# Kernel tuning notes

Measured on AMD Instinct MI355X. Metric: run time of the kernel, lower is better.

The kernel has to match this reference:

```python
"""Hybrid decoder layer: macaron half-step SwiGLU FFNs around a Hymba-style parallel-head-group token mixer.

The mixer splits its width between two head groups that read the same normalised input:
  A) LongNet-style dilated sliding-window softmax attention (NoPE, causal), mixing the
     dilation configs (128,1), (512,4), (2048,16) weighted by their softmax denominators;
  B) gated DeltaNet (Qwen3-Next style): short causal conv on q/k/v, L2-normalised q/k,
     per-head decay and beta, chunked delta rule, gated RMSNorm on the output.
Inputs: x (BATCH, SEQ, D_MODEL) float32 plus parameters. Output: (BATCH, SEQ, D_MODEL).
"""
import math
import jax, jax.numpy as jnp
from jax import lax
import numpy as np

D_MODEL = 4096
BATCH = 4
SEQ = 2048
DEPTH = 1

D_FF = 11008
ATTN_HEAD_DIM = 128
N_ATTN_HEADS = D_MODEL // (2 * ATTN_HEAD_DIM)
D_ATTN = N_ATTN_HEADS * ATTN_HEAD_DIM
DILATED_CONFIGS = ((128, 1), (512, 4), (2048, 16))
ATTN_BLOCK = 128
DN_HEAD_DIM = 128
N_DN_HEADS = D_MODEL // (2 * DN_HEAD_DIM)
D_DN = N_DN_HEADS * DN_HEAD_DIM
CONV_WIDTH = 4
CHUNK = 64
D_MIX = D_ATTN + D_DN
IN_SPLITS = (D_ATTN, D_ATTN, D_ATTN, 3 * D_DN, D_DN, N_DN_HEADS, N_DN_HEADS)
D_IN_PROJ = sum(IN_SPLITS)
EPS = 1e-6


def _rmsnorm(x, w):
    xf = x.astype(jnp.float32)
    y = xf * lax.rsqrt(jnp.mean(xf * xf, axis=-1, keepdims=True) + EPS)
    return (y * w.astype(jnp.float32)).astype(x.dtype)


def _swiglu(h, w_gate, w_up, w_down):
    return (jax.nn.silu(h @ w_gate) * (h @ w_up)) @ w_down


def _band_attention(q, k, v, steps):
    """Causal sliding window over a (residue-class) sequence: query l sees keys l-steps..l.
    q,k,v: (G, L, H, Dh). Returns running max m (G,L,H), unnormalised numerator (G,L,H,Dh),
    denominator (G,L,H), all float32 and relative to m."""
    G, L, H, Dh = q.shape
    nb = -(-L // ATTN_BLOCK)
    lp = nb * ATTN_BLOCK
    qb = jnp.pad(q, ((0, 0), (0, lp - L), (0, 0), (0, 0))).reshape(G, nb, ATTN_BLOCK, H, Dh)

    def band(t):
        t = jnp.pad(t, ((0, 0), (ATTN_BLOCK, lp - L), (0, 0), (0, 0)))
        t = t.reshape(G, nb + 1, ATTN_BLOCK, H, Dh)
        return jnp.concatenate([t[:, :-1], t[:, 1:]], axis=2)

    kw, vw = band(k), band(v)
    s = jnp.einsum('gnqhd,gnkhd->gnhqk', qb, kw, preferred_element_type=jnp.float32) * (Dh ** -0.5)
    i = jnp.arange(ATTN_BLOCK)[:, None]
    j = jnp.arange(2 * ATTN_BLOCK)[None, :]
    dist = i + ATTN_BLOCK - j
    kpos = jnp.arange(nb)[:, None, None] * ATTN_BLOCK - ATTN_BLOCK + j
    valid = (dist >= 0) & (dist <= steps) & (kpos >= 0)
    s = jnp.where(valid[:, None], s, -jnp.inf)
    m = jnp.max(s, axis=-1, keepdims=True)
    p = jnp.exp(s - m)
    den = jnp.sum(p, axis=-1)
    num = jnp.einsum('gnhqk,gnkhd->gnqhd', p, vw.astype(jnp.float32))
    m = m[..., 0].transpose(0, 1, 3, 2).reshape(G, lp, H)[:, :L]
    den = den.transpose(0, 1, 3, 2).reshape(G, lp, H)[:, :L]
    num = num.reshape(G, lp, H, Dh)[:, :L]
    return m, num, den


def _dilated_attention(q, k, v):
    """q,k,v: (B,S,H,Dh). Query t attends t, t-d, ..., t-window for each (window,d);
    keys gathered by stride via residue classes t = l*d + r; configs merged by denominators."""
    B, S, H, Dh = q.shape
    ms, nums, dens = [], [], []
    for window, d in DILATED_CONFIGS:
        L = S // d

        def to_res(t):
            return t.reshape(B, L, d, H, Dh).transpose(0, 2, 1, 3, 4).reshape(B * d, L, H, Dh)

        def from_res(t):
            rest = t.shape[2:]
            return jnp.swapaxes(t.reshape(B, d, L, *rest), 1, 2).reshape(B, S, *rest)

        m, num, den = _band_attention(to_res(q), to_res(k), to_res(v), window // d)
        ms.append(from_res(m)); nums.append(from_res(num)); dens.append(from_res(den))
    m_all = jnp.stack(ms)
    w = jnp.exp(m_all - jnp.max(m_all, axis=0, keepdims=True))
    num = jnp.sum(w[..., None] * jnp.stack(nums), axis=0)
    den = jnp.sum(w * jnp.stack(dens), axis=0)
    return num / den[..., None]


def _causal_conv(x, w):
    """Depthwise causal conv. x: (B,S,C), w: (CONV_WIDTH, C)."""
    S = x.shape[1]
    xp = jnp.pad(x, ((0, 0), (CONV_WIDTH - 1, 0), (0, 0)))
    return sum(w[i] * xp[:, i:i + S] for i in range(CONV_WIDTH))


def _gated_delta_rule(q, k, v, g, beta):
    """Chunked gated delta rule. q,k: (B,S,H,Dk), v: (B,S,H,Dv), g (log decay), beta: (B,S,H).
    S_t = a_t (I - b_t k_t k_t^T) S_{t-1} + b_t k_t v_t^T,  o_t = S_t^T q_t."""
    B, S, H, Dk = q.shape
    Dv = v.shape[-1]
    N = S // CHUNK

    def chunks(t):
        return jnp.swapaxes(t.reshape(B, N, CHUNK, H, *t.shape[3:]), 2, 3)

    q, k, v, g, beta = (chunks(t.astype(jnp.float32)) for t in (q, k, v, g, beta))
    gc = jnp.cumsum(g, axis=-1)
    idx = jnp.arange(CHUNK)
    incl = idx[:, None] >= idx[None, :]
    strict = idx[:, None] > idx[None, :]
    decay = jnp.exp(jnp.where(incl, gc[..., :, None] - gc[..., None, :], -jnp.inf))
    kb = k * beta[..., None]
    kk = jnp.einsum('bnhid,bnhjd->bnhij', kb, k)
    a = jnp.where(strict, kk * decay, 0.0) + jnp.eye(CHUNK, dtype=jnp.float32)
    rhs = jnp.concatenate([kb * jnp.exp(gc)[..., None], v * beta[..., None]], axis=-1)
    sol = lax.linalg.triangular_solve(a, rhs, left_side=True, lower=True, unit_diagonal=True)
    w_c, u_c = sol[..., :Dk], sol[..., Dk:]
    qk = jnp.einsum('bnhid,bnhjd->bnhij', q, k) * decay
    q_dec = q * jnp.exp(gc)[..., None]
    k_dec = k * jnp.exp(gc[..., -1:] - gc)[..., None]
    g_last = jnp.exp(gc[..., -1])

    def step(state, xs):
        wc, uc, qkc, qdc, kdc, glc = xs
        v_new = uc - jnp.einsum('bhcd,bhdv->bhcv', wc, state)
        o = jnp.einsum('bhcd,bhdv->bhcv', qdc, state) + jnp.einsum('bhij,bhjv->bhiv', qkc, v_new)
        state = state * glc[..., None, None] + jnp.einsum('bhcd,bhcv->bhdv', kdc, v_new)
        return state, o

    xs = tuple(jnp.moveaxis(t, 1, 0) for t in (w_c, u_c, qk, q_dec, k_dec, g_last))
    state0 = jnp.zeros((B, H, Dk, Dv), jnp.float32)
    _, o = lax.scan(step, state0, xs)
    return o.transpose(1, 0, 3, 2, 4).reshape(B, S, H, Dv)


def _hybrid_mixer(h, w_in, conv_w, a_log, dt_bias, dn_norm, w_out):
    B, S, _ = h.shape
    proj = h @ w_in
    cuts = [int(c) for c in np.cumsum(IN_SPLITS)[:-1]]
    aq, ak, av, dqkv, dz, db, da = jnp.split(proj, cuts, axis=-1)
    heads_a = lambda t: t.reshape(B, S, N_ATTN_HEADS, ATTN_HEAD_DIM)
    attn = _dilated_attention(heads_a(aq), heads_a(ak), heads_a(av))
    attn = attn.reshape(B, S, D_ATTN).astype(h.dtype)
    dqkv = jax.nn.silu(_causal_conv(dqkv, conv_w))
    dq, dk, dv = jnp.split(dqkv, 3, axis=-1)
    heads_b = lambda t: t.reshape(B, S, N_DN_HEADS, DN_HEAD_DIM).astype(jnp.float32)
    dq, dk, dv = heads_b(dq), heads_b(dk), heads_b(dv)
    l2 = lambda t: t * lax.rsqrt(jnp.sum(t * t, axis=-1, keepdims=True) + EPS)
    dq = l2(dq) * (DN_HEAD_DIM ** -0.5)
    dk = l2(dk)
    beta = jax.nn.sigmoid(db.astype(jnp.float32))
    g = -jnp.exp(a_log.astype(jnp.float32)) * jax.nn.softplus(da.astype(jnp.float32) + dt_bias.astype(jnp.float32))
    o = _gated_delta_rule(dq, dk, dv, g, beta)
    o = o * lax.rsqrt(jnp.mean(o * o, axis=-1, keepdims=True) + EPS) * dn_norm.astype(jnp.float32)
    o = o * jax.nn.silu(heads_b(dz))
    dn = o.reshape(B, S, D_DN).astype(h.dtype)
    return jnp.concatenate([attn, dn], axis=-1) @ w_out


def setup_inputs(seed: int = 0) -> dict:
    key = jax.random.key(seed)
    ks = jax.random.split(key, 20)
    f32 = jnp.float32
    nrm = lambda k, shape, fan_in: jax.random.normal(k, shape, f32) * fan_in ** -0.5
    gain = lambda k, n: 1.0 + 0.05 * jax.random.normal(k, (n,), f32)
    dt = jnp.exp(jax.random.uniform(ks[9], (N_DN_HEADS,), f32, math.log(1e-3), math.log(1e-1)))
    return {
        "x": jax.random.normal(ks[0], (BATCH, SEQ, D_MODEL), f32),
        "ffn1_norm": gain(ks[1], D_MODEL),
        "ffn1_w_gate": nrm(ks[2], (D_MODEL, D_FF), D_MODEL),
        "ffn1_w_up": nrm(ks[3], (D_MODEL, D_FF), D_MODEL),
        "ffn1_w_down": nrm(ks[4], (D_FF, D_MODEL), D_FF),
        "mix_norm": gain(ks[5], D_MODEL),
        "w_in": nrm(ks[6], (D_MODEL, D_IN_PROJ), D_MODEL),
        "conv_w": nrm(ks[7], (CONV_WIDTH, 3 * D_DN), CONV_WIDTH),
        "a_log": jnp.log(jax.random.uniform(ks[8], (N_DN_HEADS,), f32, 1.0, 16.0)),
        "dt_bias": dt + jnp.log(-jnp.expm1(-dt)),
        "dn_norm": gain(ks[10], DN_HEAD_DIM),
        "w_out": nrm(ks[11], (D_MIX, D_MODEL), D_MIX),
        "ffn2_norm": gain(ks[12], D_MODEL),
        "ffn2_w_gate": nrm(ks[13], (D_MODEL, D_FF), D_MODEL),
        "ffn2_w_up": nrm(ks[14], (D_MODEL, D_FF), D_MODEL),
        "ffn2_w_down": nrm(ks[15], (D_FF, D_MODEL), D_FF),
        "final_norm": gain(ks[16], D_MODEL),
    }


def reference(x, ffn1_norm, ffn1_w_gate, ffn1_w_up, ffn1_w_down, mix_norm, w_in, conv_w,
              a_log, dt_bias, dn_norm, w_out, ffn2_norm, ffn2_w_gate, ffn2_w_up, ffn2_w_down,
              final_norm):
    h = x
    for _ in range(DEPTH):
        h = h + 0.5 * _swiglu(_rmsnorm(h, ffn1_norm), ffn1_w_gate, ffn1_w_up, ffn1_w_down)
        h = h + _hybrid_mixer(_rmsnorm(h, mix_norm), w_in, conv_w, a_log, dt_bias, dn_norm, w_out)
        h = h + 0.5 * _swiglu(_rmsnorm(h, ffn2_norm), ffn2_w_gate, ffn2_w_up, ffn2_w_down)
    return _rmsnorm(h, final_norm)
```

## Files before the change

### kernel.hip

```cpp
#include <hip/hip_runtime.h>
#include <cstdio>
#include <cstdint>

#ifndef ONE_LAUNCH
#define ONE_LAUNCH 1
#endif
#ifndef PROBE_X
#define PROBE_X 0
#endif
#ifndef PROBE_RESETQ
#define PROBE_RESETQ 0
#endif
#ifndef PROBE_REP
#define PROBE_REP -1
#endif

constexpr int M = 8192, SEQ = 2048, D = 4096, FF = 11008, NPROJ = 14368, NPROJ_MAIN = 14336, NH = 16, HD = 128;
constexpr int PJ_Q = 0, PJ_K = 2048, PJ_V = 4096, PJ_DQKV = 6144, PJ_DZ = 12288;
constexpr int LDD = D + 64, LDF = FF + 64, LDP = NPROJ_MAIN + 64;
constexpr float FIXS = 16777216.0f;
constexpr float EPS = 1e-6f;

__device__ __forceinline__ int fresh_lane() { int l; asm volatile("v_mbcnt_lo_u32_b32 %0, -1, 0\n\tv_mbcnt_hi_u32_b32 %0, -1, %0" : "=v"(l)); return l; }

namespace pg8 {
#define PG8_LAS __attribute__((address_space(3)))
typedef unsigned short bf16_t;
typedef short bf16x8 __attribute__((ext_vector_type(8)));
typedef float f32x4 __attribute__((ext_vector_type(4)));
typedef unsigned u32x4 __attribute__((ext_vector_type(4)));
constexpr int BM = 256, BK = 64, HALF = 128, HTB = HALF * BK * 2  , STAGE_BYTES = 8 * HTB, NXCD = 8, WGM = 8;

__host__ __device__ __forceinline__ int lds_byte(int r, int c) { const int st = (r >> 4) * 2 + (c >> 5), rr = r & 15, cc = c & 31, ob = rr * 64 + cc * 2; return st * 1024 + (ob ^ (((ob >> 9) & 1) << 5)); }
__host__ __device__ __forceinline__ void stage_rc(int b, int& R, int& C) { const int st = b / 1024, sb = b % 1024, swz = sb ^ (((sb >> 9) & 1) << 5); R = (st >> 1) * 16 + swz / 64; C = (st & 1) * 32 + (swz % 64) / 2; }
__host__ __device__ __forceinline__ int perm32(int rho) { const int n = rho >> 4, i = rho & 15; return 8 * (i >> 2) + 4 * n + (i & 3); }

struct Unit { int pm, pn; };
struct Gemm { const bf16_t* A; const bf16_t* Bt; int M, N, K, lda, ldb; };

struct StaticOrder {
    int nM, nN, nwg, G, c;
    __host__ __device__ void init(int M, int N, int G_, int c_) { nM = M / BM; nN = N / BM; nwg = nM * nN; G = G_; c = c_; }
    __host__ __device__ bool next(int i, Unit& u) const {
        const long L = (long)i * G + c; if (L >= nwg) return false;
        int wgid = (int)L; { const int q = nwg / NXCD, r = nwg % NXCD, xcd = wgid % NXCD, off = wgid / NXCD; wgid = (xcd < r ? xcd * (q + 1) : r * (q + 1) + (xcd - r) * q) + off; }
        const int nig = WGM * nN, gid = wgid / nig, fm = gid * WGM, gsz = (nM - fm) < WGM ? (nM - fm) : WGM;
        u.pm = fm + ((wgid % nig) % gsz); u.pn = (wgid % nig) / gsz; return true;
    }
    __device__ __forceinline__ void a_ready(const Unit&) const {}
    __device__ __forceinline__ void done(const Unit&) const {}
};

__device__ __forceinline__ unsigned cvt_pk_bf16(float lo, float hi) { unsigned r; asm volatile("v_cvt_pk_bf16_f32 %0, %1, %2" : "=v"(r) : "v"(lo), "v"(hi)); return r; }
typedef float f32x2 __attribute__((ext_vector_type(2)));

__device__ __forceinline__ float rstd_of(const unsigned long long* ssq, int row) {
    const unsigned long long q = ssq[row];
    const float s = (float)q * (1.0f / FIXS);
    return rsqrtf(s * (1.0f / (float)D) + EPS);
}
__device__ __forceinline__ float silu_f(float x) { return x * __builtin_amdgcn_rcpf(1.0f + __expf(-x)); }

struct EpiGateUp {
    static constexpr bool PERM = true, AFTER_DRAIN = false;
// ... 167 lines not shown
            PG8_BAR; PG8_WAIT_L(0); PG8_MMA(0, 1, At, B1); PG8_BAR;
            PG8_LDA(At, 1, 1); PG8_STAGE(PG8_SA(1, 0), a3, voffA);
            PG8_BAR; PG8_WAIT_L(0); PG8_MMA(1, 0, At, B0); PG8_BAR; PG8_SCHED;
            PG8_STAGE_NT(PG8_SB(1, 1), b3 + hstepB, voffB);
            PG8_WAIT_V(6); PG8_BAR; PG8_MMA(1, 1, At, B1); PG8_BAR;
            }
        }
        if constexpr (ALIGN_EPI) { if (wr == 0) PG8_BAR; }
        if constexpr (!Epi::AFTER_DRAIN) { E(acc, cur, wr, wc, fr, fq); S.done(cur); }
        if (!has_next) break;
#pragma unroll
        for (int a = 0; a < 2; ++a)
#pragma unroll
            for (int b = 0; b < 2; ++b)
#pragma unroll
                for (int m = 0; m < 4; ++m)
#pragma unroll
                    for (int n = 0; n < 2; ++n) acc[a][b][m][n] = (f32x4){0.f, 0.f, 0.f, 0.f};
        cur = nxt; cA = nA; cB = nB; ++ui;
        if constexpr (ALIGN_EPI) { if (wr == 1) PG8_BAR; }
    }
    PG8_WAIT_V(0);
    if constexpr (!ALIGN_EPI) { if (wr == 0) PG8_BAR; }
    PG8_BAR;
    if constexpr (Epi::AFTER_DRAIN) { E.fused(acc, cur, wr, wc, fr, fq, lds, wid, lane); S.done(cur); }
#undef PG8_SA
#undef PG8_SB
#undef PG8_STAGE
#undef PG8_STAGE_NT
#undef PG8_LDA
#undef PG8_LDB
#undef PG8_MMA
#undef PG8_WAIT_V
#undef PG8_WAIT_L
#undef PG8_BAR
#undef PG8_SCHED
}
}

constexpr size_t MiB = 1u << 20;
constexpr size_t WS_CTL = 0, CTL_ZERO_BYTES = 1 * MiB;
constexpr size_t WS_SSQ = 256 * 1024;
constexpr size_t WS_BETA = 2 * MiB, WS_G = WS_BETA + 512 * 1024, WS_GL = 3 * MiB;
constexpr size_t WS_WGU1 = 4 * MiB, WS_WD1 = WS_WGU1 + 176 * MiB, WS_WIN = WS_WD1 + 88 * MiB, WS_WOUT = WS_WIN + 115 * MiB, WS_WGU2 = WS_WOUT + 33 * MiB, WS_WD2 = WS_WGU2 + 176 * MiB;
constexpr size_t WS_XB = WS_WD2 + 88 * MiB;
constexpr size_t WS_ACT = WS_XB + 66 * MiB;
constexpr size_t WS_PROJ = WS_ACT + 174 * MiB;
constexpr size_t WS_CONCAT = WS_PROJ + 226 * MiB;
constexpr size_t WS_QN = WS_CONCAT + 66 * MiB, WS_KN = WS_QN + 32 * MiB, WS_VN = WS_KN + 32 * MiB;
constexpr size_t WS_ORAW = WS_VN + 32 * MiB;
constexpr size_t WS_END = WS_ORAW + 64 * MiB;
static_assert((size_t)2048 * 59904 <= 174 * MiB && (size_t)2 * FF * LDD * 2 <= 176 * MiB && (size_t)D * LDF * 2 <= 88 * MiB && (size_t)NPROJ * LDD * 2 <= 115 * MiB && (size_t)D * LDD * 2 <= 33 * MiB && (size_t)M * LDD * 2 <= 66 * MiB && (size_t)M * LDF * 2 <= 174 * MiB && (size_t)M * LDP * 2 <= 226 * MiB, "d_ws map");
constexpr int CW_BAR = 4096;
constexpr int CW_TQ = 8192 + 64, CW_DONE = 8192 + 128;
constexpr int CW_AQ = 8192;

constexpr int RING_BYTES = 131072;
constexpr int P0_SCR_BYTES = 8 * 64 * 65 * 4;
constexpr int LDSCTL_OFF = 163328, MISC_OFF = LDSCTL_OFF + 320;
constexpr int LDS_BYTES = 163840;
static_assert(P0_SCR_BYTES <= LDSCTL_OFF && MISC_OFF + 128 <= LDS_BYTES, "LDS map");

#define GAS __attribute__((address_space(1)))
#define LAS __attribute__((address_space(3)))
typedef unsigned short bf16;
typedef float f32x4 __attribute__((ext_vector_type(4)));
typedef float f32x2 __attribute__((ext_vector_type(2)));
typedef float f32x16 __attribute__((ext_vector_type(16)));
typedef unsigned u32x4 __attribute__((ext_vector_type(4)));
typedef unsigned u32x2 __attribute__((ext_vector_type(2)));
typedef short bf16x8 __attribute__((ext_vector_type(8)));
constexpr int NWAVES = 8;

__device__ __forceinline__ unsigned pk2(float lo, float hi) { return pg8::cvt_pk_bf16(lo, hi); }
__device__ __forceinline__ float bf_lo(unsigned w) { return __uint_as_float(w << 16); }
__device__ __forceinline__ float bf_hi(unsigned w) { return __uint_as_float(w & 0xffff0000u); }
__device__ __forceinline__ float bf2f(bf16 v) { return __uint_as_float(((unsigned)v) << 16); }
__device__ __forceinline__ float wave_sum(float v) {
#pragma unroll
    for (int o = 1; o < 64; o <<= 1) v += __shfl_xor(v, o);
    return v;
}
__device__ __forceinline__ float wave_max(float v) {
#pragma unroll
    for (int o = 1; o < 64; o <<= 1) v = fmaxf(v, __shfl_xor(v, o));
    return v;
}

#define XB_TMO      128
#define XB_XCNT(j)  (256  + 64 * (j))
#define XB_XSUB(j)  (1280 + 64 * (j))
#define XB_XGEN(j)  (2304 + 64 * (j))
#define XB_TOP      3328
#define XB_TOPGEN   3392
#define XCD_BAR_WORDS 3456
#define XB_SPIN_CAP (1u << 18)

__device__ __forceinline__ unsigned xb_ld(unsigned* p)              { return __hip_atomic_load(p, __ATOMIC_RELAXED, __HIP_MEMORY_SCOPE_AGENT); }
__device__ __forceinline__ unsigned xb_add(unsigned* p, unsigned v) { return __hip_atomic_fetch_add(p, v, __ATOMIC_RELAXED, __HIP_MEMORY_SCOPE_AGENT); }
__device__ __forceinline__ unsigned xb_xcc_id() { return (unsigned)__builtin_amdgcn_s_getreg((3 << 11) | 20) & 0xFu; }
#define XB_SPIN(cond, bar) do { unsigned _sp = 0; while (cond) { __builtin_amdgcn_s_sleep(1); \
    if ((++_sp & 255u) == 0u) { if (xb_ld(&(bar)[XB_TMO])) break; if (_sp > XB_SPIN_CAP) { atomicAdd(&(bar)[XB_TMO], 1u); break; } } } } while (0)

struct XcdBarrier {
    unsigned* bar; unsigned x;
    volatile LAS unsigned* st;
    int w;
// ... 89 lines not shown
#pragma unroll
    for (int r = 0; r < 16; ++r) sacc[r] += sacc2[r];
    float tmax = -1e30f;
    const int dbase = lq - k0 - 4 * hh;
#pragma unroll
    for (int r = 0; r < 16; ++r) { const unsigned dd = (unsigned)(dbase - ((r & 3) + 8 * (r >> 2)));
        const float sv = dd <= 128u ? sacc[r] * SC : -INFINITY; sacc[r] = sv; tmax = fmaxf(tmax, sv); }
    tmax = fmaxf(tmax, __shfl_xor(tmax, 32));
    const float mnew = fmaxf(mrun, tmax);
    const float alpha = __builtin_amdgcn_exp2f(mrun - mnew);
#pragma unroll
    for (int dt = 0; dt < 4; ++dt)
#pragma unroll
        for (int r = 0; r < 16; ++r) oacc[dt][r] *= alpha;
    float psum = 0.f;
#pragma unroll
    for (int r = 0; r < 16; ++r) { const float p = __builtin_amdgcn_exp2f(sacc[r] - mnew); sacc[r] = p; psum += p; }
    psum += __shfl_xor(psum, 32);
    lrun = lrun * alpha + psum; mrun = mnew;
    const bf16x8 pf0 = pack_step(sacc, 0), pf1 = pack_step(sacc, 1);
#pragma unroll
    for (int dt = 0; dt < 4; ++dt) {
        const LAS unsigned char* vp = vb + troff + dt * 64;
        const v4i16_t a0 = tr16(vp), a1 = tr16(vp + 8 * 320), a2 = tr16(vp + 16 * 320), a3 = tr16(vp + 24 * 320);
        const bf16x8 A0 = __builtin_shufflevector(a0, a1, 0, 1, 2, 3, 4, 5, 6, 7), A1 = __builtin_shufflevector(a2, a3, 0, 1, 2, 3, 4, 5, 6, 7);
        oacc[dt] = __builtin_amdgcn_mfma_f32_32x32x16_bf16(A0, pf0, oacc[dt], 0, 0, 0);
        oacc[dt] = __builtin_amdgcn_mfma_f32_32x32x16_bf16(A1, pf1, oacc[dt], 0, 0, 0);
    }
}
__device__ __forceinline__ void attn_wg(const bf16* PROJ, bf16* CONCAT, int wu, LAS unsigned char* L, int tid, int lane, int wave) {
    const int half = wu & 1, bh = (wu >> 1) & 63, blk = 3 - (wu >> 7), h = bh & 15, b = bh >> 4;
    const int rho = 4 * (wave & 3) + 2 * half + (wave >> 2);
    const int i = lane & 31, hh = lane >> 5, l0 = blk * 32;
    const int tq = 16 * (l0 + i) + rho;
    const size_t rowbase = (size_t)b * SEQ;
    bf16x8 qf[8];
    { const bf16* qp = PROJ + (rowbase + tq) * LDP + PJ_Q + h * HD + 8 * hh;
#pragma unroll
      for (int s = 0; s < 8; ++s) qf[s] = *(const bf16x8*)(qp + 16 * s); }
    f32x16 oacc[4];
#pragma unroll
    for (int dt = 0; dt < 4; ++dt)
#pragma unroll
        for (int r = 0; r < 16; ++r) oacc[dt][r] = 0.f;
    float mrun = -1e30f, lrun = 0.f;
    const int g16 = lane >> 4, i16 = lane & 15;
    const int troff = (4 * (g16 >> 1) + (i16 >> 2)) * 320 + (16 * (g16 & 1) + 4 * (i16 & 3)) * 2;
    const bf16* kbase = PROJ + rowbase * LDP + PJ_K + h * HD;
    const bf16* vbase = PROJ + rowbase * LDP + PJ_V + h * HD;
    constexpr int TILE = ATT_VS_BYTES;
    __syncthreads();
    { const int kA = 512 * blk - 128 > 0 ? 512 * blk - 128 : 0, nt = (512 * blk + 511 - kA) / 32 + 1;
      const int row = tid >> 4, ch = tid & 15, lq = tq;
      const bf16* kp = kbase + 8 * ch; const bf16* vp = vbase + 8 * ch;
      LAS unsigned char* kw = L + row * 272 + 16 * ch; LAS unsigned char* vw = L + ATT_KS_BYTES + row * 320 + 16 * ch;
      u32x4 k0r, v0r, k1r, v1r;
#define ATT_LDA(KR, VR, J) do { int tok_ = kA + 32 * (J) + row; tok_ = tok_ < SEQ - 1 ? tok_ : SEQ - 1; KR = *(const u32x4*)(kp + (size_t)tok_ * LDP); VR = *(const u32x4*)(vp + (size_t)tok_ * LDP); } while (0)
#define ATT_STA(KR, VR, P) do { *(LAS u32x4*)(kw + (P) * TILE) = KR; *(LAS u32x4*)(vw + (P) * TILE) = VR; } while (0)
      ATT_LDA(k0r, v0r, 0); ATT_LDA(k1r, v1r, 1);
      ATT_STA(k0r, v0r, 0);
      __syncthreads();
      for (int j = 0; j < nt; j += 2) {
          if (j + 2 < nt) ATT_LDA(k0r, v0r, j + 2);
          att_tile(L, L + ATT_KS_BYTES, kA + 32 * j, lq, i, hh, troff, qf, oacc, mrun, lrun);
          ATT_STA(k1r, v1r, 1);
          __syncthreads();
          if (j + 3 < nt) ATT_LDA(k1r, v1r, j + 3);
          att_tile(L + TILE, L + TILE + ATT_KS_BYTES, kA + 32 * (j + 1), lq, i, hh, troff, qf, oacc, mrun, lrun);
          if (j + 2 < nt) ATT_STA(k0r, v0r, 0);
          __syncthreads();
      }
#undef ATT_LDA
#undef ATT_STA
    }
    { const int kB = 4 * l0 - 128 > 0 ? 4 * l0 - 128 : 0, nt = (4 * l0 + 127 - kB) / 32 + 1;
      const int grp = wave >> 2, tg = tid & 255, row = tg >> 3, ch = 2 * (tg & 7), rd = rho & 3, lq = 4 * (l0 + i) + (rho >> 2);
      LAS unsigned char* gb = L + grp * 2 * TILE;
      u32x4 kr0, kr1, vr0, vr1;
      { int tok = ((kB + row) << 2) + rd; tok = tok < SEQ - 1 ? tok : SEQ - 1; const bf16* kp = kbase + (size_t)tok * LDP + 8 * ch; const bf16* vp = vbase + (size_t)tok * LDP + 8 * ch;
        kr0 = *(const u32x4*)kp; kr1 = *(const u32x4*)(kp + 8); vr0 = *(const u32x4*)vp; vr1 = *(const u32x4*)(vp + 8); }
      { LAS u32x4* kd = (LAS u32x4*)(gb + row * 272 + 16 * ch); kd[0] = kr0; kd[1] = kr1; LAS u32x4* vd = (LAS u32x4*)(gb + ATT_KS_BYTES + row * 320 + 16 * ch); vd[0] = vr0; vd[1] = vr1; }
      __syncthreads();
      for (int j = 0; j < nt; ++j) {
          const bool more = j + 1 < nt;
          if (more) { int tok = ((kB + 32 * (j + 1) + row) << 2) + rd; tok = tok < SEQ - 1 ? tok : SEQ - 1; const bf16* kp = kbase + (size_t)tok * LDP + 8 * ch; const bf16* vp = vbase + (size_t)tok * LDP + 8 * ch;
              kr0 = *(const u32x4*)kp; kr1 = *(const u32x4*)(kp + 8); vr0 = *(const u32x4*)vp; vr1 = *(const u32x4*)(vp + 8); }
          const LAS unsigned char* tb = gb + (j & 1) * TILE;
          att_tile(tb, tb + ATT_KS_BYTES, kB + 32 * j, lq, i, hh, troff, qf, oacc, mrun, lrun);
          if (more) { LAS unsigned char* nb = gb + ((j + 1) & 1) * TILE; LAS u32x4* kd = (LAS u32x4*)(nb + row * 272 + 16 * ch); kd[0] = kr0; kd[1] = kr1;
              LAS u32x4* vd = (LAS u32x4*)(nb + ATT_KS_BYTES + row * 320 + 16 * ch); vd[0] = vr0; vd[1] = vr1; }
          __syncthreads();
      } }
    { const int kC = l0 - 128 > 0 ? l0 - 128 : 0, nt = (l0 + 31 - kC) / 32 + 1, lq = l0 + i;
      LAS unsigned char* wb = L + wave * TILE;
      u32x4 kst[8], vst[8];
#define ATT_LOADC(K0) do { _Pragma("unroll") for (int jj_ = 0; jj_ < 8; ++jj_) { int tok_ = (((K0) + 4 * jj_ + g16) << 4) + rho; tok_ = tok_ < SEQ - 1 ? tok_ : SEQ - 1; \
        kst[jj_] = *(const u32x4*)(kbase + (size_t)tok_ * LDP + 8 * i16); vst[jj_] = *(const u32x4*)(vbase + (size_t)tok_ * LDP + 8 * i16); } } while (0)
      for (int j = 0; j < nt; ++j) {
          ATT_LOADC(kC + 32 * j);
#pragma unroll
          for (int jj = 0; jj < 8; ++jj) { *(LAS u32x4*)(wb + (4 * jj + g16) * 272 + i16 * 16) = kst[jj]; *(LAS u32x4*)(wb + ATT_KS_BYTES + (4 * jj + g16) * 320 + i16 * 16) = vst[jj]; }
          att_tile(wb, wb + ATT_KS_BYTES, kC + 32 * j, lq, i, hh, troff, qf, oacc, mrun, lrun);
      }
#undef ATT_LOADC
    }
    const float inv = 1.0f / lrun;
    bf16* op = CONCAT + (rowbase + tq) * LDD + h * HD + 4 * hh;
#pragma unroll
    for (int dt = 0; dt < 4; ++dt)
#pragma unroll
        for (int g = 0; g < 4; ++g) { u32x2 w; w.x = cvtpk_c(oacc[dt][4 * g] * inv, oacc[dt][4 * g + 1] * inv); w.y = cvtpk_c(oacc[dt][4 * g + 2] * inv, oacc[dt][4 * g + 3] * inv);
            *(u32x2*)(op + 32 * dt + 8 * g) = w; }
}

constexpr int DN_NW = 0, DN_QD = 16896, DN_QK = 33792, DN_KDT = 42496, DN_BLK = 59904;
constexpr int CL_KS = 0, CL_QS = 17408, CL_KT = 34816, CL_VT = 53248, CL_AS = 71680, CL_TW = 89088, CL_TU = 98304, CL_TB = 107520, CL_QK = 116736, CL_TT = 125440, CL_A10 = 128000, CL_GC = 130560, CL_END = 131072;
static_assert(CL_END <= LDSCTL_OFF && 2 * DN_BLK <= LDSCTL_OFF, "DeltaNet LDS maps");
__device__ __forceinline__ int crow16(int reg, int hh) { return (reg & 3) + 8 * (reg >> 2) + 4 * hh; }
__device__ __forceinline__ bf16x8 ld_perm(const LAS unsigned char* p) {
    const v4i16_t lo = *(const LAS v4i16_t*)p, hi = *(const LAS v4i16_t*)(p + 16); return __builtin_shufflevector(lo, hi, 0, 1, 2, 3, 4, 5, 6, 7); }

__device__ __forceinline__ void dn_chunk_local(int unit, const bf16* PROJ, const float* conv_w, const float* GLOG, const float* BETA, unsigned char* blocks, float* Ubuf, float* GL,
                                               LAS unsigned char* L, int tid, int lane, int wave) {
    asm volatile("" : "+v"(tid), "+v"(lane), "+s"(wave));
    const int n = unit & 31, bh = unit >> 5, h = bh & 15, b = bh >> 4, hh = lane >> 5;
    const int m0 = b * SEQ + 64 * n;
    unsigned char* blk = blocks + (size_t)unit * DN_BLK;
// ... 253 lines not shown
    extern __shared__ __attribute__((aligned(16))) unsigned char lds[];
    LAS unsigned char* L = (LAS unsigned char*)lds;
    volatile LAS unsigned* MISC = (volatile LAS unsigned*)(L + MISC_OFF);
    const int wave = __builtin_amdgcn_readfirstlane((int)threadIdx.x >> 6);
    int lane = fresh_lane(), tid = wave * 64 + lane;
#define REFRESH_IDS() do { lane = fresh_lane(); tid = wave * 64 + lane; } while (0)
    const int G = gridDim.x; const int bx = blockIdx.x; const int vcu = (G % 8 == 0) ? (bx % 8) * (G / 8) + bx / 8 : bx;
    const int gw = vcu * NWAVES + wave, NGW = G * NWAVES;
    unsigned char* ws = args.ws;
    unsigned* ctl = (unsigned*)(ws + WS_CTL);
    const float* x = args.in[0];
    float* out = args.out;
    unsigned long long* ssq = (unsigned long long*)(ws + WS_SSQ);
    float* BETA = (float*)(ws + WS_BETA); float* GLOG = (float*)(ws + WS_G);
    bf16* Wgu1 = (bf16*)(ws + WS_WGU1); bf16* Wd1 = (bf16*)(ws + WS_WD1); bf16* Win = (bf16*)(ws + WS_WIN); bf16* Wout = (bf16*)(ws + WS_WOUT);
    bf16* Wgu2 = (bf16*)(ws + WS_WGU2); bf16* Wd2 = (bf16*)(ws + WS_WD2);
    bf16* XB = (bf16*)(ws + WS_XB); bf16* ACT = (bf16*)(ws + WS_ACT); bf16* PROJ = (bf16*)(ws + WS_PROJ); bf16* CONCAT = (bf16*)(ws + WS_CONCAT);
    unsigned char* DNB = ws + WS_ACT; float* UBUF = (float*)(ws + WS_QN); float* GLAST = (float*)(ws + WS_GL); float* ORAW = (float*)(ws + WS_ORAW);

    for (int u = tid; u < (LDS_BYTES - LDSCTL_OFF) / 4; u += NWAVES * 64) ((LAS unsigned*)(L + LDSCTL_OFF))[u] = 0u;
    __syncthreads();
    XcdBarrier bar; bar.bar = ctl + CW_BAR; bar.x = 0; bar.st = nullptr; bar.w = wave;
#if ONE_LAUNCH
    bar = xcd_barrier_post(ctl + CW_BAR, MISC + 8); bar.w = wave;
#define GRID_BAR() xcd_barrier(bar)
#else
#define GRID_BAR() do { } while (0)
#endif
    const int lo = args.ph_lo, hi = args.ph_hi;
#define IN(k) (lo <= (k) && (k) < hi)
#define BOTH(k) (IN(k) && IN((k) + 1))

    constexpr int T_GU = (D / 64) * (FF / 64), T_DN = (FF / 64) * (D / 64), NT_IN = (NPROJ + 63) / 64, T_IN = (D / 64) * NT_IN, T_OUT = (D / 64) * (D / 64);
    constexpr int NITEMS = 4 * T_GU + 2 * T_DN + T_IN + T_OUT, NI0 = 2 * T_GU + T_DN + T_IN, NCB = (NITEMS - NI0) / 64;
    static_assert((NITEMS - NI0) % 64 == 0, "deferred conversion tiles come in whole batches");
#define P0T_SET(x, pw_, pg_, pt_, pk_, pn_, pkk_, pnn_, pld_, pb_, po_) do { x##W = (pw_); x##G = (pg_); x##T = (pt_); x##K = (pk_); x##N = (pn_); x##k0 = (pkk_); x##n0 = (pnn_); x##ld = (pld_); x##blk = (pb_); x##off = (po_); } while (0)
#define P0T_RESOLVE(x, item) do { int r_ = (item); \
            if (r_ < 2 * T_GU) { const int wh_ = r_ / T_GU; r_ -= wh_ * T_GU; P0T_SET(x, args.in[2 + wh_], args.in[1], Wgu1, D, FF, 64 * (r_ / (FF / 64)), 64 * (r_ % (FF / 64)), LDD, 256, 128 * wh_); break; } r_ -= 2 * T_GU; \
            if (r_ < T_DN) { P0T_SET(x, args.in[4], nullptr, Wd1, FF, D, 64 * (r_ / (D / 64)), 64 * (r_ % (D / 64)), LDF, 128, 0); break; } r_ -= T_DN; \
            if (r_ < T_IN) { P0T_SET(x, args.in[6], args.in[5], Win, D, NPROJ, 64 * (r_ / NT_IN), 64 * (r_ % NT_IN), LDD, 128, 0); break; } r_ -= T_IN; \
            if (r_ < T_OUT) { P0T_SET(x, args.in[11], nullptr, Wout, D, D, 64 * (r_ / (D / 64)), 64 * (r_ % (D / 64)), LDD, 128, 0); break; } r_ -= T_OUT; \
            if (r_ < 2 * T_GU) { const int wh_ = r_ / T_GU; r_ -= wh_ * T_GU; P0T_SET(x, args.in[13 + wh_], args.in[12], Wgu2, D, FF, 64 * (r_ / (FF / 64)), 64 * (r_ % (FF / 64)), LDD, 256, 128 * wh_); break; } r_ -= 2 * T_GU; \
            P0T_SET(x, args.in[15], nullptr, Wd2, FF, D, 64 * (r_ / (D / 64)), 64 * (r_ % (D / 64)), LDF, 128, 0); } while (0)
#define P0_RUN(first, end, stride) do { if ((first) < (end)) { \
            f32x4 va[16], vb[16]; P0T_DECL(a); P0T_DECL(b); \
            P0T_RESOLVE(a, (first)); p0_load(aW, aN, ak0, an0, lane, va); \
            for (int it = (first); it < (end); it += 2 * (stride)) {             \
                const bool hb = it + (stride) < (end); if (hb) { P0T_RESOLVE(b, it + (stride)); p0_load(bW, bN, bk0, bn0, lane, vb); } \
                p0_finish(aT, aG, aN, ak0, an0, ald, ablk, aoff, lane, va, scr); \
                if (!hb) break; \
                const bool ha = it + 2 * (stride) < (end); if (ha) { P0T_RESOLVE(a, it + 2 * (stride)); p0_load(aW, aN, ak0, an0, lane, va); } \
                p0_finish(bT, bG, bN, bk0, bn0, bld, bblk, boff, lane, vb, scr); \
            } } } while (0)
    constexpr int NTD = NITEMS - NI0;
#define TAIL_FILL(k) do { REFRESH_IDS(); __syncthreads(); \
        if (tid == 0) __hip_atomic_fetch_add(ctl + CW_DONE + 64 * (k), 1u, __ATOMIC_RELAXED, __HIP_MEMORY_SCOPE_AGENT); \
        LAS float* scr = (LAS float*)(L + wave * (64 * 65 * 4)); \
        for (;;) { unsigned d_ = 0u, t_ = 0u; \
            if (lane == 0) { d_ = __hip_atomic_load(ctl + CW_DONE + 64 * (k), __ATOMIC_RELAXED, __HIP_MEMORY_SCOPE_AGENT); if (d_ < (unsigned)G) t_ = __hip_atomic_fetch_add(ctl + CW_TQ, 1u, __ATOMIC_RELAXED, __HIP_MEMORY_SCOPE_AGENT); } \
            d_ = (unsigned)__builtin_amdgcn_readfirstlane((int)d_); t_ = (unsigned)__builtin_amdgcn_readfirstlane((int)t_); \
            if (d_ >= (unsigned)G || t_ >= (unsigned)NTD) break; \
            f32x4 va[16]; P0T_DECL(a); P0T_RESOLVE(a, NI0 + (int)t_); p0_load(aW, aN, ak0, an0, lane, va); p0_finish(aT, aG, aN, ak0, an0, ald, ablk, aoff, lane, va, scr); } } while (0)
    if (IN(0)) {
        REFRESH_IDS();
        LAS float* scr = (LAS float*)(L + wave * (64 * 65 * 4));
        P0_RUN(gw, NI0, NGW);
        for (int row = gw; row < M; row += NGW) {
            const f32x4* xr = (const f32x4*)(x + (size_t)row * D) + lane; float s = 0.f;
#pragma unroll
            for (int j = 0; j < 16; ++j) { const f32x4 v = xr[64 * j]; s += (v[0] * v[0] + v[1] * v[1]) + (v[2] * v[2] + v[3] * v[3]);
                u32x2 o; o.x = pk2(v[0], v[1]); o.y = pk2(v[2], v[3]); *(u32x2*)(XB + (size_t)row * LDD + 4 * lane + 256 * j) = o; }
            s = wave_sum(s);
            if (lane == 0) ssq[row] = (unsigned long long)(s * FIXS);
        }
        if (BOTH(0)) GRID_BAR();
    }

    if (IN(1)) {
        REFRESH_IDS();
        pg8::Gemm g{XB, Wgu1, M, 2 * FF, D, LDD, LDD}; pg8::StaticOrder S; S.init(M, 2 * FF, G, bx);
        pg8::EpiGateUp E{ACT, ssq};
        pg8::gemm_phase<pg8::EpiGateUp, pg8::StaticOrder, true, true>(L, g, S, E, wave);
        TAIL_FILL(1);
        if (BOTH(1)) GRID_BAR();
    }
    if (IN(2)) {
        REFRESH_IDS();
        pg8::Gemm g{ACT, Wd1, M, D, FF, LDF, LDF}; pg8::StaticOrder S; S.init(M, D, G, bx);
        pg8::EpiResid<true> E{x, out, XB, ssq + M, 0.5f};
        pg8::gemm_phase<pg8::EpiResid<true>, pg8::StaticOrder, true, true>(L, g, S, E, wave);
        TAIL_FILL(2);
        if (BOTH(2)) GRID_BAR();
    }
    if (IN(3)) {
        REFRESH_IDS();
        {
            for (int rt = bx; rt < M / 32; rt += G) {
                const int r = lane & 31, hh = lane >> 5;
                const bf16* ap = XB + (size_t)(32 * rt + r) * LDD + wave * 512 + 8 * hh;
                const bf16* bp = Win + (size_t)(NPROJ_MAIN + r) * LDD + wave * 512 + 8 * hh;
                f32x16 acc; for (int i = 0; i < 16; ++i) acc[i] = 0.f;
#pragma unroll 8
                for (int kk = 0; kk < 32; ++kk) { const bf16x8 a = *(const bf16x8*)(ap + 16 * kk), b = *(const bf16x8*)(bp + 16 * kk);
                    acc = __builtin_amdgcn_mfma_f32_32x32x16_bf16(a, b, acc, 0, 0, 0); }
                LAS float* red = (LAS float*)L;
                __syncthreads();
#pragma unroll
                for (int i = 0; i < 16; ++i) red[(wave * 64 + lane) * 16 + i] = acc[i];
                __syncthreads();
#pragma unroll
                for (int q = 0; q < 2; ++q) { const int idx = tid + 512 * q, ln = idx >> 4, reg = idx & 15; float s = 0.f;
#pragma unroll
                    for (int w = 0; w < 8; ++w) s += red[(w * 64 + ln) * 16 + reg];
                    const int col = ln & 31, rowi = (reg & 3) + 8 * (reg >> 2) + 4 * (ln >> 5), row = 32 * rt + rowi;
                    const float val = s * pg8::rstd_of(ssq + M, row);
                    if (col < 16) BETA[row * 16 + col] = 1.0f / (1.0f + __expf(-val));
                    else { const int h = col - 16; const float z = val + args.in[9][h]; const float sp = fmaxf(z, 0.f) + log1pf(__expf(-fabsf(z)));
                        GLOG[row * 16 + h] = -__expf(args.in[8][h]) * sp; } }
            }
            __syncthreads();
        }
        pg8::Gemm g{XB, Win, M, NPROJ_MAIN, D, LDD, LDD}; pg8::StaticOrder S; S.init(M, NPROJ_MAIN, G, bx);
        pg8::EpiProj E{PROJ, ssq + M};
        pg8::gemm_phase<pg8::EpiProj, pg8::StaticOrder, true, true>(L, g, S, E, wave);
        TAIL_FILL(3);
        if (BOTH(3)) GRID_BAR();
    }
    if (IN(4)) {
        REFRESH_IDS();
        for (int unit = vcu; unit < 2048; unit += G) dn_chunk_local(unit, PROJ, args.in[7], GLOG, BETA, DNB, UBUF, GLAST, L, tid, lane, wave);
        TAIL_FILL(4);
        if (BOTH(4)) GRID_BAR();
    }
    if (IN(5)) {
        REFRESH_IDS();
        if (vcu < 64) { dn_scan(vcu, DNB, UBUF, GLAST, ORAW, L, tid, lane, wave);
            REFRESH_IDS(); dn_gate_rows(vcu, ORAW, PROJ, args.in[10], CONCAT, lane, wave); REFRESH_IDS(); }
        { LAS float* scr = (LAS float*)(L + wave * (64 * 65 * 4));
          for (;;) {
            __syncthreads();
            if (tid == 0) { MISC[16] = __hip_atomic_fetch_add(ctl + CW_AQ, 1u, __ATOMIC_RELAXED, __HIP_MEMORY_SCOPE_AGENT); MISC[17] = __hip_atomic_fetch_add(ctl + CW_TQ, 64u, __ATOMIC_RELAXED, __HIP_MEMORY_SCOPE_AGENT); }
            __syncthreads();
            const unsigned qa = (unsigned)__builtin_amdgcn_readfirstlane((int)MISC[16]); unsigned qc = (unsigned)__builtin_amdgcn_readfirstlane((int)MISC[17]); if (qa >= 512u && qc >= (unsigned)NTD) break;
            REFRESH_IDS();
            if (qa < 512u) attn_wg(PROJ, CONCAT, (int)qa, L, tid, lane, wave);
            if (qc < (unsigned)NTD) {
                __syncthreads(); REFRESH_IDS(); asm volatile("" : "+s"(qc));
#define CV_T(k) (NI0 + ((int)qc + wave + 8 * (k) < NTD ? (int)qc + wave + 8 * (k) : NTD - 1))
                f32x4 va[16], vb[16]; P0T_DECL(a); P0T_DECL(b);
#define CV_LA(k) do { P0T_RESOLVE(a, CV_T(k)); p0_load(aW, aN, ak0, an0, lane, va); } while (0)
#define CV_LB(k) do { P0T_RESOLVE(b, CV_T(k)); p0_load(bW, bN, bk0, bn0, lane, vb); } while (0)
#define CV_FA() p0_finish(aT, aG, aN, ak0, an0, ald, ablk, aoff, lane, va, scr)
#define CV_FB() p0_finish(bT, bG, bN, bk0, bn0, bld, bblk, boff, lane, vb, scr)
                CV_LA(0); CV_LB(1); CV_FA(); CV_LA(2); CV_FB(); CV_LB(3); CV_FA(); CV_LA(4); CV_FB(); CV_LB(5); CV_FA(); CV_LA(6); CV_FB(); CV_LB(7); CV_FA(); CV_FB();
#undef CV_LA
#undef CV_LB
#undef CV_FA
#undef CV_FB
#undef CV_T
            }
          } }
        if (BOTH(5)) GRID_BAR();
    }
    if (IN(7)) {
        REFRESH_IDS();
        pg8::Gemm g{CONCAT, Wout, M, D, D, LDD, LDD}; pg8::StaticOrder S; S.init(M, D, G, bx);
        pg8::EpiResid<true> E{out, out, XB, ssq + 2 * M, 1.0f};
        pg8::gemm_phase<pg8::EpiResid<true>, pg8::StaticOrder, true, true>(L, g, S, E, wave);
        if (BOTH(7)) GRID_BAR();
    }
    if (IN(8)) {
        REFRESH_IDS();
        pg8::Gemm g{XB, Wgu2, M, 2 * FF, D, LDD, LDD}; pg8::StaticOrder S; S.init(M, 2 * FF, G, bx);
        pg8::EpiGateUp E{ACT, ssq + 2 * M};
        pg8::gemm_phase<pg8::EpiGateUp, pg8::StaticOrder, true, true>(L, g, S, E, wave);
        if (BOTH(8)) GRID_BAR();
    }
    if (IN(9)) {
        REFRESH_IDS();
        pg8::Gemm g{ACT, Wd2, M, D, FF, LDF, LDF}; pg8::StaticOrder S; S.init(M, D, G, bx);
        pg8::EpiResid<true, false> E{out, out, XB, ssq + 3 * M, 0.5f};
        pg8::gemm_phase<pg8::EpiResid<true, false>, pg8::StaticOrder, true, true>(L, g, S, E, wave);
        if (BOTH(9)) GRID_BAR();
    }
    if (IN(10)) {
        REFRESH_IDS();
        const float* fn = args.in[16];
        for (int row = gw; row < M; row += NGW) {
            const float rs = pg8::rstd_of(ssq + 3 * M, row);
            const u32x4* hr = (const u32x4*)(XB + (size_t)row * LDD) + lane; f32x4* orow = (f32x4*)(out + (size_t)row * D) + 2 * lane; const f32x4* gp = (const f32x4*)fn + 2 * lane;
#pragma unroll
            for (int j = 0; j < 8; ++j) { const u32x4 hv = hr[64 * j]; const f32x4 g0 = gp[128 * j], g1 = gp[128 * j + 1];
                f32x4 o0, o1; o0[0] = bf_lo(hv.x) * rs * g0[0]; o0[1] = bf_hi(hv.x) * rs * g0[1]; o0[2] = bf_lo(hv.y) * rs * g0[2]; o0[3] = bf_hi(hv.y) * rs * g0[3];
                o1[0] = bf_lo(hv.z) * rs * g1[0]; o1[1] = bf_hi(hv.z) * rs * g1[1]; o1[2] = bf_lo(hv.w) * rs * g1[2]; o1[3] = bf_hi(hv.w) * rs * g1[3];
                orow[128 * j] = o0; orow[128 * j + 1] = o1; }
        }
    }
#if PROBE_X
    if (IN(11)) {
        pg8::Gemm g{XB, Wgu1, M, 2 * FF, D, LDD, LDD}; pg8::StaticOrder S; S.init(M, 2 * FF, G, bx);
        pg8::EpiNull E{(float*)(ws + WS_ORAW)};
        pg8::gemm_phase<pg8::EpiNull, pg8::StaticOrder, true, true>(L, g, S, E, wave);
    }
    if (IN(12)) {
        pg8::Gemm g{XB, Wgu1, M, 2 * FF, D, LDD, LDD}; pg8::MaskOrder S; S.init(M, 2 * FF, G, bx); S.mm = 1; S.mn = 1;
        pg8::EpiNull E{(float*)(ws + WS_ORAW)};
        pg8::gemm_phase<pg8::EpiNull, pg8::MaskOrder, true, true>(L, g, S, E, wave);
    }
    if (IN(13)) {
        pg8::Gemm g{XB, Wgu1, M, 2 * FF, D, LDD, LDD}; pg8::StaticOrder S; S.init(M, 2 * FF, G, bx);
        pg8::EpiGateUp E{ACT, ssq};
        pg8::gemm_phase<pg8::EpiGateUp, pg8::StaticOrder, true, true>(L, g, S, E, wave);
    }
    if (IN(14)) {
        pg8::Gemm g{ACT, Wd1, M, D, FF, LDF, LDF}; pg8::StaticOrder S; S.init(M, D, G, bx);
        pg8::EpiNull E{(float*)(ws + WS_ORAW)};
        pg8::gemm_phase<pg8::EpiNull, pg8::StaticOrder, true, true>(L, g, S, E, wave);
    }
#endif
#undef TAIL_FILL
#undef P0_RUN
#undef P0T_RESOLVE
#undef P0T_SET
#undef IN
#undef BOTH
}

extern "C" void kernel_launch(void* const* d_in, const int* in_sizes, int n_in, void* d_out, int out_size, void* d_ws, size_t ws_size, hipStream_t stream) {
    static int grid = 0;
    if (grid == 0) {
        if (n_in != 17 || in_sizes[0] != M * D || out_size != M * D || ws_size < WS_END) { fprintf(stderr, "kernel_launch: unexpected shapes (n_in %d, in0 %d, out %d, ws %zu < %zu); nothing launched\n", n_in, n_in > 0 ? in_sizes[0] : -1, out_size, ws_size, (size_t)WS_END); grid = -1; return; }
        int dev = 0, cus = 0, per_cu = 0;
        if (hipGetDevice(&dev) != hipSuccess || hipDeviceGetAttribute(&cus, hipDeviceAttributeMultiprocessorCount, dev) != hipSuccess) { fprintf(stderr, "kernel_launch: device query failed\n"); grid = -1; return; }
        if (hipFuncSetAttribute((const void*)fwd, hipFuncAttributeMaxDynamicSharedMemorySize, LDS_BYTES) != hipSuccess) { fprintf(stderr, "kernel_launch: hipFuncSetAttribute failed\n"); grid = -1; return; }
        if (hipOccupancyMaxActiveBlocksPerMultiprocessor(&per_cu, (const void*)fwd, NWAVES * 64, LDS_BYTES) != hipSuccess || per_cu < 1) fprintf(stderr, "kernel_launch: note: occupancy query reports %d workgroups per CU\n", per_cu);
        (void)hipGetLastError();
        grid = cus;
    }
    if (grid < 0) return;
    if (hipMemsetAsync((char*)d_ws + WS_CTL, 0, CTL_ZERO_BYTES, stream) != hipSuccess) { fprintf(stderr, "kernel_launch: memset failed\n"); return; }
    Args a{};
    for (int i = 0; i < 17; ++i) a.in[i] = (const float*)d_in[i];
    a.out = (float*)d_out; a.ws = (unsigned char*)d_ws;
#if ONE_LAUNCH
    a.ph_lo = 0; a.ph_hi = NPH;
    hipLaunchKernelGGL(fwd, dim3(grid), dim3(NWAVES * 64), LDS_BYTES, stream, a);
#else
    for (int k = 0; k < NPH; ++k) { a.ph_lo = k; a.ph_hi = k + 1; for (int r = 0; r < (k == PROBE_REP ? 2 : 1); ++r) { if (r == 1 && PROBE_RESETQ) (void)hipMemsetAsync((char*)d_ws + CW_AQ * 4, 0, 4, stream); hipLaunchKernelGGL(fwd, dim3(grid), dim3(NWAVES * 64), LDS_BYTES, stream, a); } }
#endif
#if PROBE_X
    a.ph_lo = 10 + PROBE_X; a.ph_hi = 11 + PROBE_X; hipLaunchKernelGGL(fwd, dim3(grid), dim3(NWAVES * 64), LDS_BYTES, stream, a);
#endif
    const hipError_t le = hipPeekAtLastError();
    if (le != hipSuccess) fprintf(stderr, "kernel_launch: launch failed: %s\n", hipGetErrorName(le));
}
```

Baseline: 5.366 ms.

## Defer weight-conversion tail work into attention queue and simplify attention tile pipeline

```diff
diff --git a/kernel.hip b/kernel.hip
--- a/kernel.hip
+++ b/kernel.hip
@@ -10,6 +10,15 @@
 #endif
 #ifndef PROBE_RESETQ
 #define PROBE_RESETQ 0
+#endif
+#ifndef DEFER_AT
+#define DEFER_AT 5
+#endif
+#ifndef PROBE_BARS
+#define PROBE_BARS 0
+#endif
+#ifndef QORDER
+#define QORDER 1
 #endif
 #ifndef PROBE_REP
 #define PROBE_REP -1
@@ -283,7 +292,6 @@
 constexpr size_t WS_END = WS_ORAW + 64 * MiB;
 static_assert((size_t)2048 * 59904 <= 174 * MiB && (size_t)2 * FF * LDD * 2 <= 176 * MiB && (size_t)D * LDF * 2 <= 88 * MiB && (size_t)NPROJ * LDD * 2 <= 115 * MiB && (size_t)D * LDD * 2 <= 33 * MiB && (size_t)M * LDD * 2 <= 66 * MiB && (size_t)M * LDF * 2 <= 174 * MiB && (size_t)M * LDP * 2 <= 226 * MiB, "d_ws map");
 constexpr int CW_BAR = 4096;
-constexpr int CW_TQ = 8192 + 64, CW_DONE = 8192 + 128;
 constexpr int CW_AQ = 8192;
 
 constexpr int RING_BYTES = 131072;
@@ -479,27 +487,18 @@
     __syncthreads();
     { const int kA = 512 * blk - 128 > 0 ? 512 * blk - 128 : 0, nt = (512 * blk + 511 - kA) / 32 + 1;
       const int row = tid >> 4, ch = tid & 15, lq = tq;
-      const bf16* kp = kbase + 8 * ch; const bf16* vp = vbase + 8 * ch;
-      LAS unsigned char* kw = L + row * 272 + 16 * ch; LAS unsigned char* vw = L + ATT_KS_BYTES + row * 320 + 16 * ch;
-      u32x4 k0r, v0r, k1r, v1r;
-#define ATT_LDA(KR, VR, J) do { int tok_ = kA + 32 * (J) + row; tok_ = tok_ < SEQ - 1 ? tok_ : SEQ - 1; KR = *(const u32x4*)(kp + (size_t)tok_ * LDP); VR = *(const u32x4*)(vp + (size_t)tok_ * LDP); } while (0)
-#define ATT_STA(KR, VR, P) do { *(LAS u32x4*)(kw + (P) * TILE) = KR; *(LAS u32x4*)(vw + (P) * TILE) = VR; } while (0)
-      ATT_LDA(k0r, v0r, 0); ATT_LDA(k1r, v1r, 1);
-      ATT_STA(k0r, v0r, 0);
+      u32x4 kr, vr;
+      { int tok = kA + row; tok = tok < SEQ - 1 ? tok : SEQ - 1; kr = *(const u32x4*)(kbase + (size_t)tok * LDP + 8 * ch); vr = *(const u32x4*)(vbase + (size_t)tok * LDP + 8 * ch); }
+      *(LAS u32x4*)(L + row * 272 + 16 * ch) = kr; *(LAS u32x4*)(L + ATT_KS_BYTES + row * 320 + 16 * ch) = vr;
       __syncthreads();
-      for (int j = 0; j < nt; j += 2) {
-          if (j + 2 < nt) ATT_LDA(k0r, v0r, j + 2);
-          att_tile(L, L + ATT_KS_BYTES, kA + 32 * j, lq, i, hh, troff, qf, oacc, mrun, lrun);
-          ATT_STA(k1r, v1r, 1);
+      for (int j = 0; j < nt; ++j) {
+          const bool more = j + 1 < nt;
+          if (more) { int tok = kA + 32 * (j + 1) + row; tok = tok < SEQ - 1 ? tok : SEQ - 1; kr = *(const u32x4*)(kbase + (size_t)tok * LDP + 8 * ch); vr = *(const u32x4*)(vbase + (size_t)tok * LDP + 8 * ch); }
+          const LAS unsigned char* tb = L + (j & 1) * TILE;
+          att_tile(tb, tb + ATT_KS_BYTES, kA + 32 * j, lq, i, hh, troff, qf, oacc, mrun, lrun);
+          if (more) { LAS unsigned char* nb = L + ((j + 1) & 1) * TILE; *(LAS u32x4*)(nb + row * 272 + 16 * ch) = kr; *(LAS u32x4*)(nb + ATT_KS_BYTES + row * 320 + 16 * ch) = vr; }
           __syncthreads();
-          if (j + 3 < nt) ATT_LDA(k1r, v1r, j + 3);
-          att_tile(L + TILE, L + TILE + ATT_KS_BYTES, kA + 32 * (j + 1), lq, i, hh, troff, qf, oacc, mrun, lrun);
-          if (j + 2 < nt) ATT_STA(k0r, v0r, 0);
-          __syncthreads();
-      }
-#undef ATT_LDA
-#undef ATT_STA
-    }
+      } }
     { const int kB = 4 * l0 - 128 > 0 ? 4 * l0 - 128 : 0, nt = (4 * l0 + 127 - kB) / 32 + 1;
       const int grp = wave >> 2, tg = tid & 255, row = tg >> 3, ch = 2 * (tg & 7), rd = rho & 3, lq = 4 * (l0 + i) + (rho >> 2);
       LAS unsigned char* gb = L + grp * 2 * TILE;
@@ -859,15 +858,6 @@
                 const bool ha = it + 2 * (stride) < (end); if (ha) { P0T_RESOLVE(a, it + 2 * (stride)); p0_load(aW, aN, ak0, an0, lane, va); } \
                 p0_finish(bT, bG, bN, bk0, bn0, bld, bblk, boff, lane, vb, scr); \
             } } } while (0)
-    constexpr int NTD = NITEMS - NI0;
-#define TAIL_FILL(k) do { REFRESH_IDS(); __syncthreads(); \
-        if (tid == 0) __hip_atomic_fetch_add(ctl + CW_DONE + 64 * (k), 1u, __ATOMIC_RELAXED, __HIP_MEMORY_SCOPE_AGENT); \
-        LAS float* scr = (LAS float*)(L + wave * (64 * 65 * 4)); \
-        for (;;) { unsigned d_ = 0u, t_ = 0u; \
-            if (lane == 0) { d_ = __hip_atomic_load(ctl + CW_DONE + 64 * (k), __ATOMIC_RELAXED, __HIP_MEMORY_SCOPE_AGENT); if (d_ < (unsigned)G) t_ = __hip_atomic_fetch_add(ctl + CW_TQ, 1u, __ATOMIC_RELAXED, __HIP_MEMORY_SCOPE_AGENT); } \
-            d_ = (unsigned)__builtin_amdgcn_readfirstlane((int)d_); t_ = (unsigned)__builtin_amdgcn_readfirstlane((int)t_); \
-            if (d_ >= (unsigned)G || t_ >= (unsigned)NTD) break; \
-            f32x4 va[16]; P0T_DECL(a); P0T_RESOLVE(a, NI0 + (int)t_); p0_load(aW, aN, ak0, an0, lane, va); p0_finish(aT, aG, aN, ak0, an0, ald, ablk, aoff, lane, va, scr); } } while (0)
     if (IN(0)) {
         REFRESH_IDS();
         LAS float* scr = (LAS float*)(L + wave * (64 * 65 * 4));
@@ -888,15 +878,16 @@
         pg8::Gemm g{XB, Wgu1, M, 2 * FF, D, LDD, LDD}; pg8::StaticOrder S; S.init(M, 2 * FF, G, bx);
         pg8::EpiGateUp E{ACT, ssq};
         pg8::gemm_phase<pg8::EpiGateUp, pg8::StaticOrder, true, true>(L, g, S, E, wave);
-        TAIL_FILL(1);
         if (BOTH(1)) GRID_BAR();
     }
     if (IN(2)) {
         REFRESH_IDS();
+#if DEFER_AT == 2
+        { LAS float* scr = (LAS float*)(L + wave * (64 * 65 * 4)); P0_RUN(NI0 + gw, NITEMS, NGW); __syncthreads(); REFRESH_IDS(); }
+#endif
         pg8::Gemm g{ACT, Wd1, M, D, FF, LDF, LDF}; pg8::StaticOrder S; S.init(M, D, G, bx);
         pg8::EpiResid<true> E{x, out, XB, ssq + M, 0.5f};
         pg8::gemm_phase<pg8::EpiResid<true>, pg8::StaticOrder, true, true>(L, g, S, E, wave);
-        TAIL_FILL(2);
         if (BOTH(2)) GRID_BAR();
     }
     if (IN(3)) {
@@ -930,13 +921,11 @@
         pg8::Gemm g{XB, Win, M, NPROJ_MAIN, D, LDD, LDD}; pg8::StaticOrder S; S.init(M, NPROJ_MAIN, G, bx);
         pg8::EpiProj E{PROJ, ssq + M};
         pg8::gemm_phase<pg8::EpiProj, pg8::StaticOrder, true, true>(L, g, S, E, wave);
-        TAIL_FILL(3);
         if (BOTH(3)) GRID_BAR();
     }
     if (IN(4)) {
         REFRESH_IDS();
         for (int unit = vcu; unit < 2048; unit += G) dn_chunk_local(unit, PROJ, args.in[7], GLOG, BETA, DNB, UBUF, GLAST, L, tid, lane, wave);
-        TAIL_FILL(4);
         if (BOTH(4)) GRID_BAR();
     }
     if (IN(5)) {
@@ -946,17 +935,23 @@
         { LAS float* scr = (LAS float*)(L + wave * (64 * 65 * 4));
           for (;;) {
             __syncthreads();
-            if (tid == 0) { MISC[16] = __hip_atomic_fetch_add(ctl + CW_AQ, 1u, __ATOMIC_RELAXED, __HIP_MEMORY_SCOPE_AGENT); MISC[17] = __hip_atomic_fetch_add(ctl + CW_TQ, 64u, __ATOMIC_RELAXED, __HIP_MEMORY_SCOPE_AGENT); }
+            if (tid == 0) MISC[16] = __hip_atomic_fetch_add(ctl + CW_AQ, 1u, __ATOMIC_RELAXED, __HIP_MEMORY_SCOPE_AGENT);
             __syncthreads();
-            const unsigned qa = (unsigned)__builtin_amdgcn_readfirstlane((int)MISC[16]); unsigned qc = (unsigned)__builtin_amdgcn_readfirstlane((int)MISC[17]); if (qa >= 512u && qc >= (unsigned)NTD) break;
+            const unsigned q = MISC[16]; if (q >= 512u + (DEFER_AT == 5 ? (unsigned)NCB : 0u)) break;
             REFRESH_IDS();
-            if (qa < 512u) attn_wg(PROJ, CONCAT, (int)qa, L, tid, lane, wave);
-            if (qc < (unsigned)NTD) {
-                __syncthreads(); REFRESH_IDS(); asm volatile("" : "+s"(qc));
-#define CV_T(k) (NI0 + ((int)qc + wave + 8 * (k) < NTD ? (int)qc + wave + 8 * (k) : NTD - 1))
+#if QORDER == 0
+            const bool conv = DEFER_AT == 5 ? (q < 1024u ? (q & 1u) != 0u : true) : false; const int idx = DEFER_AT == 5 ? (q < 1024u ? (int)(q >> 1) : (int)(q - 512u)) : (int)q;
+#elif QORDER == 1
+            const bool conv = q >= 512u; const int idx = conv ? (int)(q - 512u) : (int)q;
+#else
+            const bool conv = q < (unsigned)NCB; const int idx = conv ? (int)q : (int)(q - (unsigned)NCB);
+#endif
+            if (!conv) attn_wg(PROJ, CONCAT, idx, L, tid, lane, wave);
+            else {
+                const int first = NI0 + idx * 64 + wave;
                 f32x4 va[16], vb[16]; P0T_DECL(a); P0T_DECL(b);
-#define CV_LA(k) do { P0T_RESOLVE(a, CV_T(k)); p0_load(aW, aN, ak0, an0, lane, va); } while (0)
-#define CV_LB(k) do { P0T_RESOLVE(b, CV_T(k)); p0_load(bW, bN, bk0, bn0, lane, vb); } while (0)
+#define CV_LA(k) do { P0T_RESOLVE(a, first + 8 * (k)); p0_load(aW, aN, ak0, an0, lane, va); } while (0)
+#define CV_LB(k) do { P0T_RESOLVE(b, first + 8 * (k)); p0_load(bW, bN, bk0, bn0, lane, vb); } while (0)
 #define CV_FA() p0_finish(aT, aG, aN, ak0, an0, ald, ablk, aoff, lane, va, scr)
 #define CV_FB() p0_finish(bT, bG, bN, bk0, bn0, bld, bblk, boff, lane, vb, scr)
                 CV_LA(0); CV_LB(1); CV_FA(); CV_LA(2); CV_FB(); CV_LB(3); CV_FA(); CV_LA(4); CV_FB(); CV_LB(5); CV_FA(); CV_LA(6); CV_FB(); CV_LB(7); CV_FA(); CV_FB();
@@ -964,7 +959,6 @@
 #undef CV_LB
 #undef CV_FA
 #undef CV_FB
-#undef CV_T
             }
           } }
         if (BOTH(5)) GRID_BAR();
@@ -1003,6 +997,9 @@
                 orow[128 * j] = o0; orow[128 * j + 1] = o1; }
         }
     }
+#if PROBE_BARS
+    for (int r = 0; r < PROBE_BARS; ++r) GRID_BAR();
+#endif
 #if PROBE_X
     if (IN(11)) {
         pg8::Gemm g{XB, Wgu1, M, 2 * FF, D, LDD, LDD}; pg8::StaticOrder S; S.init(M, 2 * FF, G, bx);
@@ -1025,7 +1022,6 @@
         pg8::gemm_phase<pg8::EpiNull, pg8::StaticOrder, true, true>(L, g, S, E, wave);
     }
 #endif
-#undef TAIL_FILL
 #undef P0_RUN
 #undef P0T_RESOLVE
 #undef P0T_SET
```

Result: no change. 5.297 ms (-1.3%).
